# Optimization experiments

Measured on AMD Instinct MI355X. Metric: run time of the kernel, lower is better.

The kernel has to match this reference:

```python
import math
import jax, jax.numpy as jnp
from jax import lax

D_MODEL = 1024
BATCH = 8
SEQ = 8192
DEPTH = 2
DEC_BATCH = 32
DEC_SEQ = 16
PAST_LEN = 2048

CHUNK = 64
Q_BLOCK = 128
DA_HEADS = 8
DA_HEAD_DIM = 64
DA_K_ROW = 2 * DA_HEAD_DIM
DA_V_DIM = 2 * DA_HEAD_DIM
ROPE_DIM = DA_HEAD_DIM // 4
ROPE_THETA = 500000.0
GLA_HEADS = 4
GLA_DK = D_MODEL // 2 // GLA_HEADS
GLA_DV = D_MODEL // GLA_HEADS
GLA_RANK = 16
GLA_GATE_NORM = 16.0
D_FF = 2816
CONV_W = 3
EPS = 1e-6
DA_QK = DA_HEADS * 2 * DA_HEAD_DIM
DA_V = DA_HEADS * DA_V_DIM
GLA_QK = GLA_HEADS * GLA_DK
GLA_V = GLA_HEADS * GLA_DV
D_IN = 2 * DA_QK + DA_V + 2 * GLA_QK + 2 * GLA_V + GLA_RANK + 2 * D_MODEL


def _rmsnorm(x, w):
    xf = x.astype(jnp.float32)
    y = xf * lax.rsqrt(jnp.mean(xf * xf, axis=-1, keepdims=True) + EPS)
    return (y * w.astype(jnp.float32)).astype(x.dtype)


def _rope(x, pos):
    half = ROPE_DIM // 2
    inv = ROPE_THETA ** (-jnp.arange(half, dtype=jnp.float32) * 2.0 / ROPE_DIM)
    ang = pos.astype(jnp.float32)[:, None] * inv[None, :]
    cos = jnp.cos(ang)[None, :, None, None, :].astype(x.dtype)
    sin = jnp.sin(ang)[None, :, None, None, :].astype(x.dtype)
    x1 = x[..., :half]
    x2 = x[..., half:ROPE_DIM]
    return jnp.concatenate([x1 * cos - x2 * sin, x2 * cos + x1 * sin, x[..., ROPE_DIM:]], axis=-1)


def _diff_weights(s, lam):
    p = jax.nn.softmax(s, axis=-1)
    return p[:, :, 0] - lam * p[:, :, 1]


def _diff_attn_prompt(q, k, v, lam):
    B, S = q.shape[0], q.shape[1]
    nb = S // Q_BLOCK
    qb = jnp.moveaxis(q.reshape(B, nb, Q_BLOCK, DA_HEADS, 2, DA_HEAD_DIM), 1, 0)
    kpos = jnp.arange(S)
    vf = v.astype(jnp.float32)
    scale = DA_HEAD_DIM ** -0.5

    def block(args):
        qi, bi = args
        s = jnp.einsum('bqhcd,bkhcd->bhcqk', qi, k).astype(jnp.float32) * scale
        qpos = bi * Q_BLOCK + jnp.arange(Q_BLOCK)
        limit = (qpos // CHUNK + 1) * CHUNK
        mask = kpos[None, :] < limit[:, None]
        s = jnp.where(mask, s, -jnp.inf)
        w = _diff_weights(s, lam)
        return jnp.einsum('bhqk,bkhd->bqhd', w, vf)

    o = lax.map(block, (qb, jnp.arange(nb)))
    return jnp.moveaxis(o, 0, 1).reshape(B, S, DA_HEADS, DA_V_DIM)


def _diff_attn_sample(q, k_all, v_all, lam):
    s = jnp.einsum('bqhcd,bkhcd->bhcqk', q, k_all).astype(jnp.float32) * (DA_HEAD_DIM ** -0.5)
    w = _diff_weights(s, lam)
    return jnp.einsum('bhqk,bkhd->bqhd', w, v_all.astype(jnp.float32))


def _gla_chunk(S, inp):
    q, k, v, g = inp
    C = q.shape[2]
    b = jnp.cumsum(g, axis=2)
    o_inter = jnp.einsum('bhtk,bhkv->bhtv', q * jnp.exp(b), S)
    causal = jnp.tril(jnp.ones((C, C), dtype=bool))
    rel = b[:, :, :, None, :] - b[:, :, None, :, :]
    decay = jnp.exp(jnp.where(causal[:, :, None], rel, -jnp.inf))
    A = jnp.sum(q[:, :, :, None, :] * k[:, :, None, :, :] * decay, axis=-1)
    o = o_inter + jnp.einsum('bhts,bhsv->bhtv', A, v)
    b_last = b[:, :, -1:, :]
    S_new = (jnp.exp(b_last[:, :, 0, :])[..., None] * S
             + jnp.einsum('bhsk,bhsv->bhkv', k * jnp.exp(b_last - b), v))
    return S_new, o


def _gla(q, k, v, g, S0):
    B, H, L = q.shape[0], q.shape[1], q.shape[2]
    C = CHUNK if L % CHUNK == 0 else L
    n = L // C

    def split(t):
        return jnp.moveaxis(t.reshape(B, H, n, C, t.shape[-1]), 2, 0)

    S, o = lax.scan(_gla_chunk, S0, (split(q), split(k), split(v), split(g)))
    o = jnp.moveaxis(o, 0, 2).reshape(B, H, L, GLA_DV)
    return o, S


def _layer(x, pos, kv_past, S0, conv_past, li, w_in, w_gk2, b_gk2, lq1, lk1, lq2, lk2,
           da_norm_w, gla_norm_w, w_o, pre_mix_w, post_mix_w, pre_ffn_w, post_ffn_w,
           w_up, conv_w, conv_b, w_down):
    B, L = x.shape[0], x.shape[1]
    f32 = jnp.float32
    xn = _rmsnorm(x, pre_mix_w)
    proj = xn @ w_in
    sizes = (DA_QK, DA_QK, DA_V, GLA_QK, GLA_QK, GLA_V, GLA_V, GLA_RANK, D_MODEL)
    cuts = []
    acc = 0
    for sz in sizes:
        acc += sz
        cuts.append(acc)
    qa, ka, va, qg, kg, vg, rg, lr, ga, gb = jnp.split(proj, cuts, axis=-1)

    qa = _rope(qa.reshape(B, L, DA_HEADS, 2, DA_HEAD_DIM), pos)
    ka = _rope(ka.reshape(B, L, DA_HEADS, 2, DA_HEAD_DIM), pos)
    va = va.reshape(B, L, DA_HEADS, DA_V_DIM)
    lam_init = 0.8 - 0.6 * math.exp(-0.3 * li)
    lam = (jnp.exp(jnp.sum(lq1.astype(f32) * lk1.astype(f32)))
           - jnp.exp(jnp.sum(lq2.astype(f32) * lk2.astype(f32))) + lam_init)
    if kv_past is None:
        oa = _diff_attn_prompt(qa, ka, va, lam)
    else:
        k_past, v_past = kv_past
        P = k_past.shape[1]
        k_all = jnp.concatenate(
            [k_past.reshape(B, P, DA_HEADS, 2, DA_HEAD_DIM).astype(ka.dtype), ka], axis=1)
        v_all = jnp.concatenate([v_past.astype(va.dtype), va], axis=1)
        oa = _diff_attn_sample(qa, k_all, v_all, lam)
    oa = (_rmsnorm(oa, da_norm_w) * (1.0 - lam_init)).reshape(B, L, D_MODEL).astype(x.dtype)
    new_k = ka.reshape(B, L, DA_HEADS, DA_K_ROW)
    new_v = va

    def heads(t, d):
        return t.reshape(B, L, GLA_HEADS, d).transpose(0, 2, 1, 3).astype(f32)

    gk = jax.nn.log_sigmoid((lr @ w_gk2 + b_gk2).astype(f32)) / GLA_GATE_NORM
    og, S_new = _gla(heads(qg, GLA_DK) * (GLA_DK ** -0.5), heads(kg, GLA_DK),
                     heads(vg, GLA_DV), heads(gk, GLA_DK), S0.astype(f32))
    og = og.transpose(0, 2, 1, 3)
    og = _rmsnorm(og, gla_norm_w) * jax.nn.silu(rg.astype(f32)).reshape(B, L, GLA_HEADS, GLA_DV)
    ob = og.reshape(B, L, D_MODEL).astype(x.dtype)

    merged = jax.nn.sigmoid(ga) * oa + jax.nn.sigmoid(gb) * ob
    h = x + _rmsnorm(merged @ w_o, post_mix_w)

    hn = _rmsnorm(h, pre_ffn_w)
    u, g = jnp.split(hn @ w_up, [D_FF], axis=-1)
    gpad = jnp.concatenate([conv_past.astype(g.dtype), g], axis=1)
    gc = conv_b + sum(conv_w[j] * gpad[:, j:j + L] for j in range(CONV_W))
    ffn = (jax.nn.gelu(gc, approximate=True) * u) @ w_down
    out = h + _rmsnorm(ffn, post_ffn_w)
    return out, new_k, new_v, S_new, gpad[:, -(CONV_W - 1):]


def setup_inputs(seed: int = 0) -> dict:
    key = jax.random.key(seed)
    ks = jax.random.split(key, 32)
    nrm = jax.random.normal
    f32 = jnp.float32
    return {
        "x_prompt": nrm(ks[0], (BATCH, SEQ, D_MODEL), f32),
        "x_sample": nrm(ks[1], (DEC_BATCH, DEC_SEQ, D_MODEL), f32),
        "cache_k": nrm(ks[2], (DEPTH, DEC_BATCH, PAST_LEN, DA_HEADS, DA_K_ROW), f32),
        "cache_v": nrm(ks[3], (DEPTH, DEC_BATCH, PAST_LEN, DA_HEADS, DA_V_DIM), f32),
        "state_gla": nrm(ks[4], (DEPTH, DEC_BATCH, GLA_HEADS, GLA_DK, GLA_DV), f32),
        "state_conv": nrm(ks[5], (DEPTH, DEC_BATCH, CONV_W - 1, D_FF), f32),
        "w_in": nrm(ks[6], (DEPTH, D_MODEL, D_IN), f32) * D_MODEL ** -0.5,
        "w_gk2": nrm(ks[7], (DEPTH, GLA_RANK, GLA_QK), f32) * GLA_RANK ** -0.5,
        "b_gk2": nrm(ks[8], (DEPTH, GLA_QK), f32) * 0.1,
        "lambda_q1": nrm(ks[9], (DEPTH, DA_HEAD_DIM), f32) * 0.1,
        "lambda_k1": nrm(ks[10], (DEPTH, DA_HEAD_DIM), f32) * 0.1,
        "lambda_q2": nrm(ks[11], (DEPTH, DA_HEAD_DIM), f32) * 0.1,
        "lambda_k2": nrm(ks[12], (DEPTH, DA_HEAD_DIM), f32) * 0.1,
        "da_norm_w": 1.0 + 0.05 * nrm(ks[13], (DEPTH, DA_V_DIM), f32),
        "gla_norm_w": 1.0 + 0.05 * nrm(ks[14], (DEPTH, GLA_DV), f32),
        "w_o": nrm(ks[15], (DEPTH, D_MODEL, D_MODEL), f32) * D_MODEL ** -0.5,
        "pre_mix_w": 1.0 + 0.05 * nrm(ks[16], (DEPTH, D_MODEL), f32),
        "post_mix_w": 1.0 + 0.05 * nrm(ks[17], (DEPTH, D_MODEL), f32),
        "pre_ffn_w": 1.0 + 0.05 * nrm(ks[18], (DEPTH, D_MODEL), f32),
        "post_ffn_w": 1.0 + 0.05 * nrm(ks[19], (DEPTH, D_MODEL), f32),
        "w_up": nrm(ks[20], (DEPTH, D_MODEL, 2 * D_FF), f32) * D_MODEL ** -0.5,
        "conv_w": nrm(ks[21], (DEPTH, CONV_W, D_FF), f32) * CONV_W ** -0.5,
        "conv_b": nrm(ks[22], (DEPTH, D_FF), f32) * 0.02,
        "w_down": nrm(ks[23], (DEPTH, D_FF, D_MODEL), f32) * D_FF ** -0.5,
    }


def reference(x_prompt, x_sample, cache_k, cache_v, state_gla, state_conv,
              w_in, w_gk2, b_gk2, lambda_q1, lambda_k1, lambda_q2, lambda_k2,
              da_norm_w, gla_norm_w, w_o, pre_mix_w, post_mix_w, pre_ffn_w, post_ffn_w,
              w_up, conv_w, conv_b, w_down):
    B, S = x_prompt.shape[0], x_prompt.shape[1]
    L = x_sample.shape[1]
    P = cache_k.shape[2]
    pos_p = jnp.arange(S)
    pos_s = P + jnp.arange(L)
    hp, hs = x_prompt, x_sample
    kp_l, vp_l, sp_l, cp_l = [], [], [], []
    ks_l, vs_l, ss_l, cs_l = [], [], [], []
    for li in range(DEPTH):
        params = (w_in[li], w_gk2[li], b_gk2[li], lambda_q1[li], lambda_k1[li],
                  lambda_q2[li], lambda_k2[li], da_norm_w[li], gla_norm_w[li], w_o[li],
                  pre_mix_w[li], post_mix_w[li], pre_ffn_w[li], post_ffn_w[li],
                  w_up[li], conv_w[li], conv_b[li], w_down[li])
        S0_p = jnp.zeros((B, GLA_HEADS, GLA_DK, GLA_DV), jnp.float32)
        conv0_p = jnp.zeros((B, CONV_W - 1, D_FF), x_prompt.dtype)
        hp, kp, vp, sp, cp = _layer(hp, pos_p, None, S0_p, conv0_p, li, *params)
        hs, kn, vn, sn, cn = _layer(hs, pos_s, (cache_k[li], cache_v[li]),
                                    state_gla[li], state_conv[li], li, *params)
        kp_l.append(kp); vp_l.append(vp); sp_l.append(sp); cp_l.append(cp)
        ks_l.append(kn); vs_l.append(vn); ss_l.append(sn.astype(state_gla.dtype)); cs_l.append(cn)
    return (hp, hs,
            jnp.stack(kp_l), jnp.stack(vp_l), jnp.stack(sp_l), jnp.stack(cp_l),
            jnp.stack(ks_l), jnp.stack(vs_l), jnp.stack(ss_l), jnp.stack(cs_l))
```

## Files before the change

### kernel.hip

```cpp
#include <hip/hip_runtime.h>
#include <cstdio>
#include <cstdint>
#include <cmath>
__device__ __forceinline__ int opaque_tid() { int t = threadIdx.x; asm volatile("" : "+v"(t)); return t; }
namespace pg8 {
#define PG8_LAS __attribute__((address_space(3)))
typedef unsigned short bf16_t;
typedef short bf16x8 __attribute__((ext_vector_type(8)));
typedef float f32x4 __attribute__((ext_vector_type(4)));
typedef unsigned u32x4 __attribute__((ext_vector_type(4)));
constexpr int BM = 256, BK = 64, HALF = 128, HTB = HALF * BK * 2  , STAGE_BYTES = 8 * HTB, NXCD = 8, WGM = 8;

__host__ __device__ __forceinline__ int lds_byte(int r, int c) { const int st = (r >> 4) * 2 + (c >> 5), rr = r & 15, cc = c & 31, ob = rr * 64 + cc * 2; return st * 1024 + (ob ^ (((ob >> 9) & 1) << 5)); }
__host__ __device__ __forceinline__ void stage_rc(int b, int& R, int& C) { const int st = b / 1024, sb = b % 1024, swz = sb ^ (((sb >> 9) & 1) << 5); R = (st >> 1) * 16 + swz / 64; C = (st & 1) * 32 + (swz % 64) / 2; }
__host__ __device__ __forceinline__ int perm32(int rho) { const int n = rho >> 4, i = rho & 15; return 8 * (i >> 2) + 4 * n + (i & 3); }

struct Unit { int pm, pn, ko; };
struct Gemm { const __attribute__((address_space(1))) bf16_t* A; const __attribute__((address_space(1))) bf16_t* Bt; int M, N, K, ld; };

struct StaticOrder {
    int nM, nN, nwg, G, c;
    __host__ __device__ void init(int M, int N, int G_, int c_) { nM = M / BM; nN = N / BM; nwg = nM * nN; G = G_; c = c_; }
    __host__ __device__ bool next(int i, Unit& u) const {
        const long L = (long)i * G + c; if (L >= nwg) return false;
// ... 93 lines not shown
            PG8_BAR; PG8_WAIT_L(0); PG8_MMA(1, 0, At, B0); PG8_BAR; PG8_SCHED;
            PG8_STAGE(PG8_SB(1, 1), b3 + hstep, voffB);
            PG8_WAIT_V(6); PG8_BAR; PG8_MMA(1, 1, At, B1); PG8_BAR;
            }
        }
        if constexpr (ALIGN_EPI) { if (wr == 0) PG8_BAR; }
        if constexpr (!Epi::AFTER_DRAIN) { E(acc, cur, wr, wc, fr, fq); S.done(cur); }
        if (!has_next) break;
#pragma unroll
        for (int a = 0; a < 2; ++a)
#pragma unroll
            for (int b = 0; b < 2; ++b)
#pragma unroll
                for (int m = 0; m < 4; ++m)
#pragma unroll
                    for (int n = 0; n < 2; ++n) acc[a][b][m][n] = (f32x4){0.f, 0.f, 0.f, 0.f};
        cur = nxt; cA = nA; cB = nB; ++ui;
        if constexpr (ALIGN_EPI) { if (wr == 1) PG8_BAR; }
    }
    PG8_WAIT_V(0);
    if constexpr (!ALIGN_EPI) { if (wr == 0) PG8_BAR; }
    PG8_BAR;
    if constexpr (Epi::AFTER_DRAIN) { E.fused(acc, cur, wr, wc, fr, fq, lds, wid, lane); S.done(cur); }
#undef PG8_SA
#undef PG8_SB
#undef PG8_STAGE
#undef PG8_LDA
#undef PG8_LDB
#undef PG8_MMA
#undef PG8_WAIT_V
#undef PG8_WAIT_L
#undef PG8_BAR
#undef PG8_SCHED
}
}

#define GAS __attribute__((address_space(1)))
#define LAS __attribute__((address_space(3)))
typedef unsigned short bf16;
typedef short bf16x8 __attribute__((ext_vector_type(8)));
typedef short s16x4 __attribute__((ext_vector_type(4)));
typedef float f32x4 __attribute__((ext_vector_type(4)));
typedef float f32x2 __attribute__((ext_vector_type(2)));
typedef float f32x16 __attribute__((ext_vector_type(16)));
typedef unsigned u32x4 __attribute__((ext_vector_type(4)));
typedef unsigned u32x2 __attribute__((ext_vector_type(2)));

constexpr int DM = 1024, NB = 8, SEQ = 8192, DEPTH = 2, DB = 32, DL = 16, PAST = 2048;
constexpr int MP = NB * SEQ;
constexpr int MS = DB * DL;
constexpr int MT = MP + MS;
constexpr int DFF = 2816, DIN = 8208, NIN = 8704;
constexpr float EPS = 1e-6f;
constexpr float C2 = 0.125f * 1.4426950408889634f;
constexpr int NWAVES = 8;

constexpr size_t O_Y = 0;
constexpr size_t O_KP = (size_t)MT * DM;
constexpr size_t O_VP = O_KP + (size_t)DEPTH * MP * DM;
constexpr size_t O_GP = O_VP + (size_t)DEPTH * MP * DM;
constexpr size_t O_CP = O_GP + (size_t)DEPTH * NB * 4 * 128 * 256;
constexpr size_t O_KS = O_CP + (size_t)DEPTH * NB * 2 * DFF;
constexpr size_t O_VS = O_KS + (size_t)DEPTH * MS * DM;
constexpr size_t O_GS = O_VS + (size_t)DEPTH * MS * DM;
constexpr size_t O_CS = O_GS + (size_t)DEPTH * DB * 4 * 128 * 256;
constexpr size_t O_END = O_CS + (size_t)DEPTH * DB * 2 * DFF;

constexpr size_t MiB = 1u << 20, HMiB = 1u << 19;
constexpr size_t WS_CTL = 0, CTL_ZERO_BYTES = 1 * MiB;
constexpr size_t WS_ROPE = 1 * MiB;
constexpr size_t WS_DG = 1 * MiB + HMiB;
constexpr size_t WS_W = 2 * MiB;
constexpr size_t W_IN = 0, W_O = 17 * MiB, W_UP = 19 * MiB, W_DN = 30 * MiB, W_LAYER = 35 * MiB + HMiB;
constexpr size_t WS_SLOC = 74 * MiB;
constexpr size_t UB = (size_t)MT * DM * 2;
constexpr size_t WS_XN = 112 * MiB;
constexpr size_t WS_QA = WS_XN + UB, WS_KA = WS_QA + UB, WS_VA = WS_KA + UB, WS_QG = WS_VA + UB, WS_KG = WS_QG + UB / 2, WS_VG = WS_KG + UB / 2,
                 WS_RG = WS_VG + UB, WS_GK = WS_RG + UB, WS_GA = WS_GK + UB / 2, WS_GB = WS_GA + UB, WS_PEND = WS_GB + UB;
constexpr size_t WS_UG = WS_QA;
constexpr size_t WS_ACT = WS_UG + (size_t)MT * 5632 * 2;
constexpr size_t WS_TMP = WS_PEND;
constexpr size_t WS_OA = WS_TMP + 2 * UB;
constexpr size_t WS_PART = WS_OA + UB;
constexpr size_t WS_END = WS_PART + (size_t)11 * MS * DM * 4;
static_assert(WS_ACT + (size_t)MT * DFF * 2 <= WS_PEND, "ws overlay");
static_assert(WS_W + 2 * W_LAYER <= WS_SLOC && WS_SLOC + 32 * MiB <= WS_XN, "ws map");
constexpr int CW_BAR = 4096;

constexpr int RING_BYTES = 131072, MISC_OFF = RING_BYTES, LDS_BYTES = 147456;

__device__ __forceinline__ float bf2f(bf16 b) { return __uint_as_float((unsigned)b << 16); }
__device__ __forceinline__ float bflo(unsigned u) { return __uint_as_float(u << 16); }
__device__ __forceinline__ float bfhi(unsigned u) { return __uint_as_float(u & 0xffff0000u); }
typedef __bf16 bf16x2_t __attribute__((ext_vector_type(2)));
__device__ __forceinline__ unsigned pk2(float lo, float hi) { f32x2 v = {lo, hi}; bf16x2_t b = __builtin_convertvector(v, bf16x2_t); return __builtin_bit_cast(unsigned, b); }
__device__ __forceinline__ bf16 f2bf(float f) { return (bf16)(pk2(f, 0.f) & 0xffffu); }
template <int M> __device__ __forceinline__ float shx(float v) { return __int_as_float(__builtin_amdgcn_ds_swizzle(__float_as_int(v), 0x1F | (M << 10))); }
__device__ __forceinline__ float sum32x(float v) { auto r = __builtin_amdgcn_permlane32_swap(__float_as_uint(v), __float_as_uint(v), false, false); return __uint_as_float(r[0]) + __uint_as_float(r[1]); }
__device__ __forceinline__ float max32x(float v) { auto r = __builtin_amdgcn_permlane32_swap(__float_as_uint(v), __float_as_uint(v), false, false); return fmaxf(__uint_as_float(r[0]), __uint_as_float(r[1])); }
__device__ __forceinline__ float half_sum(float v) { v += shx<1>(v); v += shx<2>(v); v += shx<4>(v); v += shx<8>(v); v += shx<16>(v); return v; }
__device__ __forceinline__ float wave_sum(float v) { return sum32x(half_sum(v)); }
__device__ __forceinline__ float frcp(float x) { return __builtin_amdgcn_rcpf(x); }
__device__ __forceinline__ float frsq(float x) { return __builtin_amdgcn_rsqf(x); }
__device__ __forceinline__ float sigmoidf_(float x) { return frcp(1.0f + __expf(-x)); }
#define LDS_WAIT() asm volatile("s_waitcnt lgkmcnt(0)" ::: "memory")
#define VM_WAIT() asm volatile("s_waitcnt vmcnt(0)" ::: "memory")

struct EpiIn {
    static constexpr bool PERM = true, AFTER_DRAIN = false;
    GAS unsigned char* ws; GAS float* kout_p; GAS float* vout_p; GAS float* kout_s; GAS float* vout_s; const GAS float* rope; const GAS float* bgk;
    template <int KIND>
    __device__ __forceinline__ void run(const pg8::f32x4 (&acc)[2][2][4][2], GAS bf16* dst, int ldc, int tcol, GAS float* fout, int frow0, int row0, bool sample, int wc, int fq) const {
        const int colw = wc * 32 + 8 * fq;
        const bool ropew = (KIND <= 1) && ((wc & 1) == 0);
        const float sgn = (fq == 0) ? -1.f : ((fq == 1) ? 1.f : 0.f);
        const bool rl = (fq < 2);
        f32x4 b0 = {0.f, 0.f, 0.f, 0.f}, b1 = b0, b2 = b0, b3 = b0;
        if (KIND == 5) { b0 = *(const GAS f32x4*)(bgk + tcol + colw); b1 = *(const GAS f32x4*)(bgk + tcol + colw + 4); b2 = *(const GAS f32x4*)(bgk + tcol + 128 + colw); b3 = *(const GAS f32x4*)(bgk + tcol + 128 + colw + 4); }
#pragma unroll
        for (int ai = 0; ai < 2; ++ai)
#pragma unroll
            for (int m = 0; m < 4; ++m) {
                const int row = row0 + ai * 128 + m * 16;
                f32x4 cs0 = {1.f, 1.f, 1.f, 1.f}, cs1 = cs0, sn0 = {0.f, 0.f, 0.f, 0.f}, sn1 = sn0;
                if (KIND <= 1) { if (ropew) {
                    const int pos = sample ? (PAST + (row & 15)) : (row & (SEQ - 1));
                    const GAS f32x4* rp = (const GAS f32x4*)(rope + (size_t)pos * 16);
                    const f32x4 c0 = rp[0], c1 = rp[1], s0 = rp[2], s1 = rp[3];
#pragma unroll
                    for (int e = 0; e < 4; ++e) { cs0[e] = rl ? c0[e] : 1.f; cs1[e] = rl ? c1[e] : 1.f; sn0[e] = s0[e] * sgn; sn1[e] = s1[e] * sgn; }
                } }
#pragma unroll
                for (int bj = 0; bj < 2; ++bj) {
                    f32x4 v0 = acc[ai][bj][m][0], v1 = acc[ai][bj][m][1];
                    const int col = tcol + bj * 128 + colw;
                    if (KIND <= 1) { if (ropew) {
                        f32x4 o0, o1;
#pragma unroll
                        for (int e = 0; e < 4; ++e) { o0[e] = shx<16>(v0[e]); o1[e] = shx<16>(v1[e]); }
                        v0 = v0 * cs0 + o0 * sn0; v1 = v1 * cs1 + o1 * sn1;
                    } }
                    if (KIND == 1 || KIND == 2) {
                        GAS float* fo = fout + (size_t)(row - frow0) * 1024 + col;
                        __builtin_nontemporal_store(v0, (GAS f32x4*)fo); __builtin_nontemporal_store(v1, (GAS f32x4*)(fo + 4));
                    }
                    if (KIND == 0) { v0 = v0 * C2; v1 = v1 * C2; }
                    if (KIND == 3) { v0 = v0 * 0.08838834764831845f; v1 = v1 * 0.08838834764831845f; }
                    if (KIND == 5) {
                        const f32x4 ba = bj ? b2 : b0, bb = bj ? b3 : b1;
#pragma unroll
                        for (int e = 0; e < 4; ++e) {
                            float x = v0[e] + ba[e]; v0[e] = (fminf(x, 0.f) - __logf(1.f + __expf(-fabsf(x)))) * 0.0625f;
                            x = v1[e] + bb[e];       v1[e] = (fminf(x, 0.f) - __logf(1.f + __expf(-fabsf(x)))) * 0.0625f;
                        }
                    }
                    u32x4 w; w.x = pk2(v0[0], v0[1]); w.y = pk2(v0[2], v0[3]); w.z = pk2(v1[0], v1[1]); w.w = pk2(v1[2], v1[3]);
                    *(GAS u32x4*)(dst + (size_t)row * ldc + col) = w;
                }
            }
    }
    __device__ __forceinline__ void operator()(const pg8::f32x4 (&acc)[2][2][4][2], const pg8::Unit& u, int wr, int wc, int fr, int fq) const {
        const int pn = u.pn;
        const int row0 = u.pm * 256 + wr * 64 + fr;
        const bool sample = (u.pm >= 256);
        const int frow0 = sample ? MP : 0;
        if (pn < 4)       run<0>(acc, (GAS bf16*)(ws + WS_QA), 1024, pn * 256, nullptr, 0, row0, sample, wc, fq);
        else if (pn < 8)  run<1>(acc, (GAS bf16*)(ws + WS_KA), 1024, (pn - 4) * 256, sample ? kout_s : kout_p, frow0, row0, sample, wc, fq);
// ... 566 lines not shown
#pragma unroll
                for (int tb = 0; tb < 2; ++tb) { const bf16x8 a = *(const LAS bf16x8*)(lds + G_AM + (32 * tb + r32) * 144 + (16 * ss + 8 * hi) * 2);
                    o[tb] = MFMA32(a, vf[ss], o[tb]); }
        }
#pragma unroll
        for (int kb = 0; kb < 4; ++kb) {
#pragma unroll
            for (int g = 0; g < 4; ++g) { const f32x4 d4 = *(const LAS f32x4*)((LAS float*)(lds + G_DV) + 32 * kb + 8 * g + 4 * hi);
#pragma unroll
                for (int e = 0; e < 4; ++e) S[kb][4 * g + e] *= d4[e]; }
#pragma unroll
            for (int ss = 0; ss < 4; ++ss) { const bf16x8 a = *(const LAS bf16x8*)(lds + G_KDT + (32 * kb + r32) * 144 + (16 * ss + 8 * hi) * 2);
                S[kb] = MFMA32(a, vf[ss], S[kb]); }
        }
        if (FULL) {
            asm volatile("s_waitcnt lgkmcnt(0)\n\ts_barrier" ::: "memory");
            LAS float* OST = (LAS float*)lds;
#pragma unroll
            for (int tb = 0; tb < 2; ++tb)
#pragma unroll
                for (int r = 0; r < 16; ++r) OST[(32 * tb + crow(r, hi)) * 256 + 32 * w + r32] = o[tb][r];
            u32x4 erg[2], ega[2], egb[2], eoa[2];
            unsigned lo_e = (unsigned)((((MODE == 0) ? (tid >> 5) : ((tid >> 5) & 15)) * 1024 + 8 * (tid & 31)) * 2);
#define GLA_ELOADS(i0) do { asm volatile("" : "+v"(lo_e)); _Pragma("unroll") for (int i = 0; i < 2; ++i) { \
                const size_t ub = ((mc + ((MODE == 0) ? 16 * ((i0) + i) : 0)) * 1024 + h * 256) * 2; \
                erg[i] = *(const GAS u32x4*)((const GAS char*)P.RG + ub + lo_e); ega[i] = *(const GAS u32x4*)((const GAS char*)P.GA + ub + lo_e); \
                egb[i] = *(const GAS u32x4*)((const GAS char*)P.GB + ub + lo_e); eoa[i] = *(const GAS u32x4*)((const GAS char*)P.OA + ub + lo_e); } } while (0)
            GLA_ELOADS(0);
            asm volatile("s_waitcnt lgkmcnt(0)\n\ts_barrier" ::: "memory");
#pragma unroll
            for (int i0 = 0; i0 < 4; i0 += 2) {
#pragma unroll
              for (int i = 0; i < 2; ++i) {
                const int idx = tid + 512 * (i0 + i), t = idx >> 5, c8 = idx & 31;
                const f32x4 oa4 = *(const LAS f32x4*)(OST + t * 256 + 8 * c8), ob4 = *(const LAS f32x4*)(OST + t * 256 + 8 * c8 + 4);
                float ssq = (oa4.x * oa4.x + oa4.y * oa4.y) + (oa4.z * oa4.z + oa4.w * oa4.w) + (ob4.x * ob4.x + ob4.y * ob4.y) + (ob4.z * ob4.z + ob4.w * ob4.w);
                ssq = half_sum(ssq);
                const float rstd = frsq(ssq * (1.0f / 256.0f) + EPS);
                if (MODE == 0 || t < 16) {
                    const size_t off = (mc + t) * 1024 + h * 256 + 8 * c8;
                    const f32x4 gw0 = *(const GAS f32x4*)(P.gnw + 8 * c8), gw1 = *(const GAS f32x4*)(P.gnw + 8 * c8 + 4);
                    float ov[8] = {oa4.x, oa4.y, oa4.z, oa4.w, ob4.x, ob4.y, ob4.z, ob4.w}; float gwv[8] = {gw0.x, gw0.y, gw0.z, gw0.w, gw1.x, gw1.y, gw1.z, gw1.w};
                    float res[8];
#pragma unroll
                    for (int e = 0; e < 8; ++e) {
                        const unsigned ru = erg[i][e >> 1], gau = ega[i][e >> 1], gbu = egb[i][e >> 1], oau = eoa[i][e >> 1];
                        const float rv = (e & 1) ? bfhi(ru) : bflo(ru), gav = (e & 1) ? bfhi(gau) : bflo(gau), gbv = (e & 1) ? bfhi(gbu) : bflo(gbu), oav = (e & 1) ? bfhi(oau) : bflo(oau);
                        const float og = ov[e] * rstd * gwv[e] * (rv * sigmoidf_(rv));
                        res[e] = sigmoidf_(gav) * oav + sigmoidf_(gbv) * og;
                    }
                    u32x4 mo; mo.x = pk2(res[0], res[1]); mo.y = pk2(res[2], res[3]); mo.z = pk2(res[4], res[5]); mo.w = pk2(res[6], res[7]);
                    *(GAS u32x4*)(P.MG + off) = mo;
                }
              }
              if (i0 == 0) { asm volatile("" ::: "memory"); GLA_ELOADS(2); }
            }
#undef GLA_ELOADS
        }
        asm volatile("s_waitcnt lgkmcnt(0)\n\ts_barrier" ::: "memory");
    }
#undef GLA_LOADS
}
__device__ __forceinline__ void gla_store_state(GAS float* p, const f32x16 (&S)[4], int w, int r32, int hi) {
    unsigned off = (unsigned)(4 * hi * 256 + 32 * w + r32);
#pragma unroll
    for (int kb = 0; kb < 4; ++kb)
#pragma unroll
        for (int g4 = 0; g4 < 4; ++g4) {
#pragma unroll
            for (int e = 0; e < 4; ++e) p[off + e * 256] = S[kb][4 * g4 + e];
            off += 8 * 256; asm volatile("" : "+v"(off)); }
}
__device__ __forceinline__ void gla_load_state(const GAS float* p, f32x16 (&S)[4], int w, int r32, int hi) {
    unsigned off = (unsigned)(4 * hi * 256 + 32 * w + r32);
#pragma unroll
    for (int kb = 0; kb < 4; ++kb)
#pragma unroll
        for (int g4 = 0; g4 < 4; ++g4) {
#pragma unroll
            for (int e = 0; e < 4; ++e) S[kb][4 * g4 + e] = p[off + e * 256];
            off += 8 * 256; asm volatile("" : "+v"(off)); }
}

__device__ __forceinline__ void rowpass(const GAS bf16* tmp, const GAS float* part, int nks, const GAS float* xin_p, const GAS float* xin_s, GAS float* xout, const GAS float* wpost, const GAS float* wnext, GAS bf16* xn, int gw, int ngw, int lane) {
    for (int m = gw; m < MT; m += ngw) {
        const GAS u32x2* tr = (const GAS u32x2*)(tmp + (size_t)m * DM) + lane;
        const GAS float* xrow = (m < MP) ? xin_p + (size_t)m * DM : xin_s + (size_t)(m - MP) * DM;
        const GAS f32x4* xr = (const GAS f32x4*)xrow + lane;
        f32x4 tv[4], xv[4]; float s = 0.f;
#pragma unroll
        for (int j = 0; j < 4; ++j) {
            if (m < MP) { const u32x2 tb_ = tr[64 * j]; tv[j] = (f32x4){bflo(tb_.x), bfhi(tb_.x), bflo(tb_.y), bfhi(tb_.y)}; }
            else { f32x4 a_ = {0.f, 0.f, 0.f, 0.f}; for (int ks = 0; ks < nks; ++ks) a_ = a_ + *((const GAS f32x4*)(part + ((size_t)ks * MS + (m - MP)) * DM) + lane + 64 * j); tv[j] = a_; }
            xv[j] = xr[64 * j]; s += (tv[j].x * tv[j].x + tv[j].y * tv[j].y) + (tv[j].z * tv[j].z + tv[j].w * tv[j].w); }
        const float r1 = frsq(wave_sum(s) * (1.f / DM) + EPS);
        float s2 = 0.f;
#pragma unroll
        for (int j = 0; j < 4; ++j) { const f32x4 g = *((const GAS f32x4*)wpost + lane + 64 * j); xv[j] = xv[j] + tv[j] * r1 * g; s2 += (xv[j].x * xv[j].x + xv[j].y * xv[j].y) + (xv[j].z * xv[j].z + xv[j].w * xv[j].w); }
        GAS f32x4* orow = (GAS f32x4*)(xout + (size_t)m * DM) + lane;
#pragma unroll
        for (int j = 0; j < 4; ++j) orow[64 * j] = xv[j];
        if (xn) {
            const float r2 = frsq(wave_sum(s2) * (1.f / DM) + EPS);
            GAS u32x2* o8 = (GAS u32x2*)(xn + (size_t)m * DM) + lane;
#pragma unroll
            for (int j = 0; j < 4; ++j) { const f32x4 g = *((const GAS f32x4*)wnext + lane + 64 * j); u32x2 o; o.x = pk2(xv[j].x * r2 * g.x, xv[j].y * r2 * g.y); o.y = pk2(xv[j].z * r2 * g.z, xv[j].w * r2 * g.w); o8[64 * j] = o; }
        }
    }
}
__device__ __forceinline__ float gelu_tanh(float x) {
    const float u = 0.7978845608028654f * (x + 0.044715f * x * x * x);
    const float e = __expf(2.f * u);
    const float th = 1.f - 2.f * frcp(e + 1.f);
    return 0.5f * x * (1.f + th);
}
__device__ __forceinline__ void act_pass(const GAS bf16* UG, GAS bf16* ACT, const GAS float* convw, const GAS float* convb, const GAS float* sconv  ,
                                         GAS float* cout_p, GAS float* cout_s, int vcu, int G, int tid) {
    if (tid >= DFF / 8) return;
    const int c = tid * 8;
    float w0[8], w1[8], w2[8], cb[8];
#pragma unroll
    for (int e = 0; e < 8; ++e) { w0[e] = convw[c + e]; w1[e] = convw[DFF + c + e]; w2[e] = convw[2 * DFF + c + e]; cb[e] = convb[c + e]; }
    for (int strip = vcu; strip < MT / 16; strip += G) {
        const int m0 = strip * 16; const bool sample = (m0 >= MP);
        float gm2[8], gm1[8];
        if (sample) { const int b = (m0 - MP) >> 4; const GAS float* sc = sconv + (size_t)b * 2 * DFF + c;
#pragma unroll
            for (int e = 0; e < 8; ++e) { gm2[e] = sc[e]; gm1[e] = sc[DFF + e]; } }
        else if ((m0 & (SEQ - 1)) == 0) {
#pragma unroll
            for (int e = 0; e < 8; ++e) { gm2[e] = 0.f; gm1[e] = 0.f; } }
        else { const u32x4 a = *(const GAS u32x4*)(UG + (size_t)(m0 - 2) * 5632 + DFF + c), bq = *(const GAS u32x4*)(UG + (size_t)(m0 - 1) * 5632 + DFF + c);
#pragma unroll
            for (int e = 0; e < 4; ++e) { gm2[2 * e] = bflo(a[e]); gm2[2 * e + 1] = bfhi(a[e]); gm1[2 * e] = bflo(bq[e]); gm1[2 * e + 1] = bfhi(bq[e]); } }
#pragma unroll 4
        for (int i = 0; i < 16; ++i) {
            const size_t m = (size_t)m0 + i;
            const u32x4 uu = *(const GAS u32x4*)(UG + m * 5632 + c), gg = *(const GAS u32x4*)(UG + m * 5632 + DFF + c);
            float g0[8], res[8];
#pragma unroll
            for (int e = 0; e < 4; ++e) { g0[2 * e] = bflo(gg[e]); g0[2 * e + 1] = bfhi(gg[e]); }
#pragma unroll
            for (int e = 0; e < 8; ++e) { const float uv = (e & 1) ? bfhi(uu[e >> 1]) : bflo(uu[e >> 1]);
                const float gc = cb[e] + w0[e] * gm2[e] + w1[e] * gm1[e] + w2[e] * g0[e]; res[e] = gelu_tanh(gc) * uv; gm2[e] = gm1[e]; gm1[e] = g0[e]; }
            u32x4 o; o.x = pk2(res[0], res[1]); o.y = pk2(res[2], res[3]); o.z = pk2(res[4], res[5]); o.w = pk2(res[6], res[7]);
            *(GAS u32x4*)(ACT + m * DFF + c) = o;
        }
        if (sample) { const int b = (m0 - MP) >> 4; GAS float* co = cout_s + (size_t)b * 2 * DFF + c;
#pragma unroll
            for (int e = 0; e < 8; ++e) { co[e] = gm2[e]; co[DFF + e] = gm1[e]; } }
        else if ((m0 & (SEQ - 1)) == SEQ - 16) { const int b = m0 >> 13; GAS float* co = cout_p + (size_t)b * 2 * DFF + c;
#pragma unroll
            for (int e = 0; e < 8; ++e) { co[e] = gm2[e]; co[DFF + e] = gm1[e]; } }
    }
}

__device__ __forceinline__ void kv_out_rows(const GAS bf16* KA, const GAS bf16* VA, GAS float* kp, GAS float* vp, GAS float* ks, GAS float* vs, int r0, int r1, int wave, int lane) {
    for (int m = r0 + wave; m < r1; m += NWAVES) {
        const GAS u32x4* kr = (const GAS u32x4*)(KA + (size_t)m * DM) + 2 * lane; const GAS u32x4* vr = (const GAS u32x4*)(VA + (size_t)m * DM) + 2 * lane;
        const u32x4 k0 = kr[0], k1 = kr[1], v0 = vr[0], v1 = vr[1];
        GAS f32x4* ko = (GAS f32x4*)((m < MP ? kp + (size_t)m * DM : ks + (size_t)(m - MP) * DM)) + 4 * lane;
        GAS f32x4* vo = (GAS f32x4*)((m < MP ? vp + (size_t)m * DM : vs + (size_t)(m - MP) * DM)) + 4 * lane;
        __builtin_nontemporal_store(((f32x4){bflo(k0.x), bfhi(k0.x), bflo(k0.y), bfhi(k0.y)}), ko);     __builtin_nontemporal_store(((f32x4){bflo(k0.z), bfhi(k0.z), bflo(k0.w), bfhi(k0.w)}), ko + 1);
        __builtin_nontemporal_store(((f32x4){bflo(k1.x), bfhi(k1.x), bflo(k1.y), bfhi(k1.y)}), ko + 2); __builtin_nontemporal_store(((f32x4){bflo(k1.z), bfhi(k1.z), bflo(k1.w), bfhi(k1.w)}), ko + 3);
        __builtin_nontemporal_store(((f32x4){bflo(v0.x), bfhi(v0.x), bflo(v0.y), bfhi(v0.y)}), vo);     __builtin_nontemporal_store(((f32x4){bflo(v0.z), bfhi(v0.z), bflo(v0.w), bfhi(v0.w)}), vo + 1);
        __builtin_nontemporal_store(((f32x4){bflo(v1.x), bfhi(v1.x), bflo(v1.y), bfhi(v1.y)}), vo + 2); __builtin_nontemporal_store(((f32x4){bflo(v1.z), bfhi(v1.z), bflo(v1.w), bfhi(v1.w)}), vo + 3);
    }
}

__global__ void __launch_bounds__(NWAVES * 64, 2) mega_fwd(Args args) {
#define AIN(i) ((const GAS float*)args.in[i])
    extern __shared__ __attribute__((aligned(16))) unsigned char lds_raw[];
    LAS unsigned char* lds = (LAS unsigned char*)lds_raw;
    volatile LAS unsigned* MISC = (volatile LAS unsigned*)(lds + MISC_OFF);
    const int tid0 = threadIdx.x;
    const int G0 = gridDim.x; const int bx0 = blockIdx.x; const int vcu0 = (G0 % 8 == 0) ? (bx0 % 8) * (G0 / 8) + bx0 / 8 : bx0;
    GAS unsigned char* ws0 = (GAS unsigned char*)args.ws;
#define OPQ() GAS unsigned char* ws = ws0; GAS float* out = out0; asm volatile("" : "+s"(ws), "+s"(out)); int G = G0, bx = bx0, vcu = vcu0; asm volatile("" : "+s"(G), "+s"(bx), "+s"(vcu)); const int NGW = G * NWAVES; (void)NGW; (void)bx; const int tid = opaque_tid(), lane = tid & 63, wave = __builtin_amdgcn_readfirstlane(tid >> 6), gw = vcu * NWAVES + wave; (void)gw; (void)lane
#define GRID_BAR() xcd_barrier_ni(bar.bar, bar.x, bar.st)
    for (int u = tid0; u < (LDS_BYTES - MISC_OFF) / 4; u += NWAVES * 64) ((LAS unsigned*)(lds + MISC_OFF))[u] = 0u;
    __syncthreads();
    XcdBarrier bar = xcd_barrier_post((unsigned*)args.ws + CW_BAR, MISC + 8);
    (void)args.ph_lo;
#ifndef PHMASK
#define PHMASK 0xfffff
#endif
#define IN(k) true
#define EN(i) ((PHMASK >> (i)) & 1)
#ifndef REPMASK
#define REPMASK 0
#endif
// ... 46 lines not shown
          for (int rep = 0; rep < ((REP(2) && li == 0) ? 2 : 1); ++rep) {
            float lam, onem;
            { const float a = wave_sum(AIN(I_LQ1)[li * 64 + lane] * AIN(I_LK1)[li * 64 + lane]), c = wave_sum(AIN(I_LQ2)[li * 64 + lane] * AIN(I_LK2)[li * 64 + lane]);
              const float lam_init = 0.8f - 0.6f * expf(-0.3f * (float)li); lam = expf(a) - expf(c) + lam_init; onem = 1.0f - lam_init; }
            const GAS bf16* QA = (const GAS bf16*)(ws + WS_QA); const GAS bf16* KA = (const GAS bf16*)(ws + WS_KA); const GAS bf16* VA = (const GAS bf16*)(ws + WS_VA);
            const GAS float* nw = AIN(I_DANW) + li * 128;
            for (int rp = 0; rp < ((REP(10) && li == 0) ? 2 : 1); ++rp)
            if (EN(10)) for (int un = vcu; un < DB * 8; un += G)
                attn_unit<1>(lds, QA, KA, VA, (GAS bf16*)(ws + WS_OA), AIN(I_CK) + (size_t)li * DB * PAST * DM, AIN(I_CV) + (size_t)li * DB * PAST * DM, un >> 3, un & 7, 0, lam, onem, nw);
            for (int rp = 0; rp < ((REP(11) && li == 0) ? 2 : 1); ++rp)
            if (EN(11)) for (int it = vcu; it < 256; it += G) {
                GlaP P{(const GAS bf16*)(ws + WS_QG), (const GAS bf16*)(ws + WS_KG), (const GAS bf16*)(ws + WS_VG), (const GAS bf16*)(ws + WS_GK), nullptr, nullptr, nullptr, nullptr, nullptr, nullptr};
                f32x16 S[4];
#pragma unroll
                for (int kb = 0; kb < 4; ++kb)
#pragma unroll
                    for (int r = 0; r < 16; ++r) S[kb][r] = 0.f;
                float ds0 = 0.f, ds1 = 0.f;
                const int bh = it >> 3, grp = it & 7;
                gla_run<false, 0>(lds, P, (size_t)(bh >> 2) * SEQ + grp * 1024, bh & 3, 16, S, ds0, ds1);
                gla_store_state((GAS float*)(ws + WS_SLOC) + (size_t)it * 32768, S, wave, lane & 31, lane >> 5);
                if (wave == 0) { GAS float* dg = (GAS float*)(ws + WS_DG) + it * 128 + 2 * lane; dg[0] = __expf(ds0); dg[1] = __expf(ds1); }
            }
            if (EN(12)) for (int pi = vcu; pi < 2048; pi += G) {
                const int bh = (pi % 256) >> 2, s = (pi & 3) + 4 * (pi / 256);
                attn_prompt_unit(lds, QA, KA, VA, (GAS bf16*)(ws + WS_OA), bh >> 3, bh & 7, 63 - s, lam, onem, nw);
                attn_prompt_unit(lds, QA, KA, VA, (GAS bf16*)(ws + WS_OA), bh >> 3, bh & 7, s, lam, onem, nw);
            }
            GRID_BAR();
          }
        }
        if (EN(3) && IN(pb + 2)) { OPQ(); GAS unsigned char* wl = ws + WS_W + (size_t)li * W_LAYER; GAS bf16* const XN = (GAS bf16*)(ws + WS_XN); const GAS float* rope = (const GAS float*)(ws + WS_ROPE);
          for (int rep = 0; rep < ((REP(3) && li == 0) ? 2 : 1); ++rep) {
            GlaP P{(const GAS bf16*)(ws + WS_QG), (const GAS bf16*)(ws + WS_KG), (const GAS bf16*)(ws + WS_VG), (const GAS bf16*)(ws + WS_GK), (const GAS bf16*)(ws + WS_RG), (const GAS bf16*)(ws + WS_GA), (const GAS bf16*)(ws + WS_GB),
                   (const GAS bf16*)(ws + WS_OA), (GAS bf16*)(ws + WS_QA), AIN(I_GLANW) + li * 256};
            const int r32 = lane & 31, hh = lane >> 5;
            if (EN(13)) for (int it = vcu; it < 256; it += G) {
                const int bh = it >> 3, grp = it & 7;
                f32x16 S[4];
#pragma unroll
                for (int kb = 0; kb < 4; ++kb)
#pragma unroll
                    for (int r = 0; r < 16; ++r) S[kb][r] = 0.f;
                for (int j = 0; j < (NOFOLD ? 0 : grp); ++j) {
                    const GAS float* dg = (const GAS float*)(ws + WS_DG) + (size_t)(bh * 8 + j) * 128 + 4 * hh; const GAS float* sl = (const GAS float*)(ws + WS_SLOC) + (size_t)(bh * 8 + j) * 32768;
                    unsigned off = (unsigned)(4 * hh * 256 + 32 * wave + r32);
#pragma unroll
                    for (int kb = 0; kb < 4; ++kb)
#pragma unroll
                        for (int g4 = 0; g4 < 4; ++g4) { const f32x4 d4 = *(const GAS f32x4*)(dg + 32 * kb + 8 * g4);
#pragma unroll
                            for (int e = 0; e < 4; ++e) S[kb][4 * g4 + e] = S[kb][4 * g4 + e] * d4[e] + sl[off + e * 256];
                            off += 8 * 256; asm volatile("" : "+v"(off)); }
                }
                float ds0 = 0.f, ds1 = 0.f;
                gla_run<true, 0>(lds, P, (size_t)(bh >> 2) * SEQ + grp * 1024, bh & 3, 16, S, ds0, ds1);
                if (grp == 7) gla_store_state(out + O_GP + ((size_t)li * 32 + bh) * 32768, S, wave, r32, hh);
            }
            if (EN(14)) for (int it = vcu; it < DB * 4; it += G) {
                const int b = it >> 2, h = it & 3;
                const GAS float* s0 = AIN(I_SG) + ((size_t)li * DB * 4 + it) * 32768;
                f32x16 S[4];
                gla_load_state(s0, S, wave, r32, hh);
                float ds0 = 0.f, ds1 = 0.f;
                gla_run<true, 1>(lds, P, (size_t)MP + b * 16, h, 1, S, ds0, ds1);
                gla_store_state(out + O_GS + ((size_t)li * DB * 4 + it) * 32768, S, wave, r32, hh);
            }
            GRID_BAR();
          }
        }
        if (EN(4) && IN(pb + 3)) { OPQ(); GAS unsigned char* wl = ws + WS_W + (size_t)li * W_LAYER; GAS bf16* const XN = (GAS bf16*)(ws + WS_XN); const GAS float* rope = (const GAS float*)(ws + WS_ROPE);
          for (int rep = 0; rep < ((REP(4) && li == 0) ? 2 : 1); ++rep) {
            pg8::Gemm g{(const GAS pg8::bf16_t*)(ws + WS_QA), (const GAS pg8::bf16_t*)(wl + W_O), MP, DM, DM, DM}; pg8::StaticOrder S; S.init(MP, DM, G, bx);
            EpiB16 E{(GAS bf16*)(ws + WS_TMP), DM};
            pg8::gemm_phase<EpiB16, pg8::StaticOrder, true, true>(lds, g, S, E);
            { pg8::Gemm g2{(const GAS pg8::bf16_t*)(ws + WS_QA), (const GAS pg8::bf16_t*)(wl + W_O), MT, DM, 256, DM}; SplitOrder S2{G, bx, DM / 256, 256};
              EpiPart E2{(GAS float*)(ws + WS_PART), 256};
              pg8::gemm_phase<EpiPart, SplitOrder, true, true>(lds, g2, S2, E2); }
            GRID_BAR();
          }
        }
        if (EN(5) && IN(pb + 4)) { OPQ(); GAS unsigned char* wl = ws + WS_W + (size_t)li * W_LAYER; GAS bf16* const XN = (GAS bf16*)(ws + WS_XN); const GAS float* rope = (const GAS float*)(ws + WS_ROPE);
          for (int rep = 0; rep < ((REP(5) && li == 0) ? 2 : 1); ++rep) {
            rowpass((const GAS bf16*)(ws + WS_TMP), (const GAS float*)(ws + WS_PART), DM / 256, li == 0 ? AIN(I_XP) : out, li == 0 ? AIN(I_XS) : out + (size_t)MP * DM, out,
                    AIN(I_POSTMIX) + li * DM, AIN(I_PREFFN) + li * DM, XN, gw, NGW, lane);
            GRID_BAR();
          }
        }
        if (EN(6) && IN(pb + 5)) { OPQ(); GAS unsigned char* wl = ws + WS_W + (size_t)li * W_LAYER; GAS bf16* const XN = (GAS bf16*)(ws + WS_XN); const GAS float* rope = (const GAS float*)(ws + WS_ROPE);
          for (int rep = 0; rep < ((REP(6) && li == 0) ? 2 : 1); ++rep) {
            pg8::Gemm g{(const GAS pg8::bf16_t*)XN, (const GAS pg8::bf16_t*)(wl + W_UP), MT, 2 * DFF, DM, DM}; pg8::StaticOrder S; S.init(MT, 2 * DFF, G, bx);
            EpiB16 E{(GAS bf16*)(ws + WS_UG), 2 * DFF};
            pg8::gemm_phase<EpiB16, pg8::StaticOrder, true, true>(lds, g, S, E);
            GRID_BAR();
          }
        }
        if (EN(7) && IN(pb + 6)) { OPQ(); GAS unsigned char* wl = ws + WS_W + (size_t)li * W_LAYER; GAS bf16* const XN = (GAS bf16*)(ws + WS_XN); const GAS float* rope = (const GAS float*)(ws + WS_ROPE);
          for (int rep = 0; rep < ((REP(7) && li == 0) ? 2 : 1); ++rep) {
            act_pass((const GAS bf16*)(ws + WS_UG), (GAS bf16*)(ws + WS_ACT), AIN(I_CONVW) + (size_t)li * 3 * DFF, AIN(I_CONVB) + (size_t)li * DFF, AIN(I_SC) + (size_t)li * DB * 2 * DFF,
                     out + O_CP + (size_t)li * NB * 2 * DFF, out + O_CS + (size_t)li * DB * 2 * DFF, vcu, G, tid);
            GRID_BAR();
          }
        }
        if (EN(8) && IN(pb + 7)) { OPQ(); GAS unsigned char* wl = ws + WS_W + (size_t)li * W_LAYER; GAS bf16* const XN = (GAS bf16*)(ws + WS_XN); const GAS float* rope = (const GAS float*)(ws + WS_ROPE);
          for (int rep = 0; rep < ((REP(8) && li == 0) ? 2 : 1); ++rep) {
            pg8::Gemm g{(const GAS pg8::bf16_t*)(ws + WS_ACT), (const GAS pg8::bf16_t*)(wl + W_DN), MP, DM, DFF, DFF}; pg8::StaticOrder S; S.init(MP, DM, G, bx);
            EpiB16 E{(GAS bf16*)(ws + WS_TMP), DM};
            pg8::gemm_phase<EpiB16, pg8::StaticOrder, true, true>(lds, g, S, E);
            { pg8::Gemm g2{(const GAS pg8::bf16_t*)(ws + WS_ACT), (const GAS pg8::bf16_t*)(wl + W_DN), MT, DM, 256, DFF}; SplitOrder S2{G, bx, DFF / 256, 256};
              EpiPart E2{(GAS float*)(ws + WS_PART), 256};
              pg8::gemm_phase<EpiPart, SplitOrder, true, true>(lds, g2, S2, E2); }
            GRID_BAR();
          }
        }
        if (EN(9) && IN(pb + 8)) { OPQ(); GAS unsigned char* wl = ws + WS_W + (size_t)li * W_LAYER; GAS bf16* const XN = (GAS bf16*)(ws + WS_XN); const GAS float* rope = (const GAS float*)(ws + WS_ROPE);
            const bool more = (li + 1 < DEPTH);
            rowpass((const GAS bf16*)(ws + WS_TMP), (const GAS float*)(ws + WS_PART), DFF / 256, out, out + (size_t)MP * DM, out, AIN(I_POSTFFN) + li * DM, more ? AIN(I_PREMIX) + (li + 1) * DM : nullptr, more ? XN : nullptr, gw, NGW, lane);
            if (more) GRID_BAR();
        }
    }
#undef IN
}

extern "C" void kernel_launch(void* const* d_in, const int* in_sizes, int n_in, void* d_out, int out_size, void* d_ws, size_t ws_size, hipStream_t stream) {
    static int grid = 0;
    if (grid == 0) {
        if (n_in != 24 || (size_t)out_size != O_END || ws_size < WS_END) { fprintf(stderr, "kernel_launch: unexpected shapes: n_in %d out %d (want %zu) ws %zu (want %zu)\n", n_in, out_size, (size_t)O_END, ws_size, (size_t)WS_END); grid = -1; return; }
        int dev = 0, cus = 0, per_cu = 0;
        if (hipGetDevice(&dev) != hipSuccess || hipDeviceGetAttribute(&cus, hipDeviceAttributeMultiprocessorCount, dev) != hipSuccess) { grid = -1; return; }
        if (hipFuncSetAttribute((const void*)mega_fwd, hipFuncAttributeMaxDynamicSharedMemorySize, LDS_BYTES) != hipSuccess) { fprintf(stderr, "kernel_launch: hipFuncSetAttribute failed\n"); grid = -1; return; }
        if (hipOccupancyMaxActiveBlocksPerMultiprocessor(&per_cu, (const void*)mega_fwd, NWAVES * 64, LDS_BYTES) != hipSuccess || per_cu < 1) { fprintf(stderr, "kernel_launch: occupancy query reports %d\n", per_cu); }
        (void)hipGetLastError();
        grid = cus;
    }
    if (grid < 0) return;
    if (hipMemsetAsync((char*)d_ws + WS_CTL, 0, CTL_ZERO_BYTES, stream) != hipSuccess) return;
    Args a{};
    for (int i = 0; i < 24; ++i) a.in[i] = (const float*)d_in[i];
    a.out = (float*)d_out; a.ws = (unsigned char*)d_ws;
    for (int i = 0; i < 8; ++i) a.inv_freq[i] = (float)pow(500000.0, -(double)i / 8.0);
    a.ph_lo = 0; a.ph_hi = 1000;
    hipLaunchKernelGGL(mega_fwd, dim3(grid), dim3(NWAVES * 64), LDS_BYTES, stream, a);
}
```

Baseline: 11.27 ms.

## Keep residual stream in bf16 workspace and prefetch next row in rowpass

Result: faster. 10.82 ms (-4.0%).

```diff
diff --git a/kernel.hip b/kernel.hip
--- a/kernel.hip
+++ b/kernel.hip
@@ -199,7 +199,8 @@
 constexpr size_t WS_TMP = WS_PEND;
 constexpr size_t WS_OA = WS_TMP + 2 * UB;
 constexpr size_t WS_PART = WS_OA + UB;
-constexpr size_t WS_END = WS_PART + (size_t)11 * MS * DM * 4;
+constexpr size_t WS_RS = WS_PART + (size_t)11 * MS * DM * 4;
+constexpr size_t WS_END = WS_RS + UB;
 static_assert(WS_ACT + (size_t)MT * DFF * 2 <= WS_PEND, "ws overlay");
 static_assert(WS_W + 2 * W_LAYER <= WS_SLOC && WS_SLOC + 32 * MiB <= WS_XN, "ws map");
 constexpr int CW_BAR = 4096;
@@ -932,31 +933,49 @@
             off += 8 * 256; asm volatile("" : "+v"(off)); }
 }
 
-__device__ __forceinline__ void rowpass(const GAS bf16* tmp, const GAS float* part, int nks, const GAS float* xin_p, const GAS float* xin_s, GAS float* xout, const GAS float* wpost, const GAS float* wnext, GAS bf16* xn, int gw, int ngw, int lane) {
-    for (int m = gw; m < MT; m += ngw) {
-        const GAS u32x2* tr = (const GAS u32x2*)(tmp + (size_t)m * DM) + lane;
-        const GAS float* xrow = (m < MP) ? xin_p + (size_t)m * DM : xin_s + (size_t)(m - MP) * DM;
-        const GAS f32x4* xr = (const GAS f32x4*)xrow + lane;
+template <int XIN, int XOUT>
+__device__ __forceinline__ void rowpass(const GAS bf16* tmp, const GAS float* part, int nks, const GAS float* xin_p, const GAS float* xin_s, const GAS bf16* rs_in, GAS float* xout, GAS bf16* rs_out,
+                                        const GAS float* wpost, const GAS float* wnext, GAS bf16* xn, int gw, int ngw, int lane) {
+    f32x4 gp[4], gn[4];
+#pragma unroll
+    for (int j = 0; j < 4; ++j) { gp[j] = *((const GAS f32x4*)wpost + lane + 64 * j); gn[j] = xn ? *((const GAS f32x4*)wnext + lane + 64 * j) : (f32x4){0.f, 0.f, 0.f, 0.f}; }
+    u32x2 tq[4], tq_n[4]; f32x4 xq[4], xq_n[4]; u32x2 xb[4], xb_n[4];
+#define RP_LOAD(mm, T, XF, XB) do { \
+        if ((mm) < MP) { const GAS u32x2* tr_ = (const GAS u32x2*)(tmp + (size_t)(mm) * DM) + lane; _Pragma("unroll") for (int j = 0; j < 4; ++j) T[j] = tr_[64 * j]; } \
+        if (XIN == 0) { const GAS f32x4* xr_ = (const GAS f32x4*)(((mm) < MP) ? xin_p + (size_t)(mm) * DM : xin_s + (size_t)((mm) - MP) * DM) + lane; _Pragma("unroll") for (int j = 0; j < 4; ++j) XF[j] = xr_[64 * j]; } \
+        else { const GAS u32x2* xr_ = (const GAS u32x2*)(rs_in + (size_t)(mm) * DM) + lane; _Pragma("unroll") for (int j = 0; j < 4; ++j) XB[j] = xr_[64 * j]; } } while (0)
+    int m = gw;
+    if (m < MT) RP_LOAD(m, tq, xq, xb);
+    for (; m < MT; m += ngw) {
+        const int mn = m + ngw;
+        if (mn < MT) RP_LOAD(mn, tq_n, xq_n, xb_n);
         f32x4 tv[4], xv[4]; float s = 0.f;
 #pragma unroll
         for (int j = 0; j < 4; ++j) {
-            if (m < MP) { const u32x2 tb_ = tr[64 * j]; tv[j] = (f32x4){bflo(tb_.x), bfhi(tb_.x), bflo(tb_.y), bfhi(tb_.y)}; }
+            if (m < MP) tv[j] = (f32x4){bflo(tq[j].x), bfhi(tq[j].x), bflo(tq[j].y), bfhi(tq[j].y)};
             else { f32x4 a_ = {0.f, 0.f, 0.f, 0.f}; for (int ks = 0; ks < nks; ++ks) a_ = a_ + *((const GAS f32x4*)(part + ((size_t)ks * MS + (m - MP)) * DM) + lane + 64 * j); tv[j] = a_; }
-            xv[j] = xr[64 * j]; s += (tv[j].x * tv[j].x + tv[j].y * tv[j].y) + (tv[j].z * tv[j].z + tv[j].w * tv[j].w); }
+            xv[j] = (XIN == 0) ? xq[j] : (f32x4){bflo(xb[j].x), bfhi(xb[j].x), bflo(xb[j].y), bfhi(xb[j].y)};
+            s += (tv[j].x * tv[j].x + tv[j].y * tv[j].y) + (tv[j].z * tv[j].z + tv[j].w * tv[j].w); }
         const float r1 = frsq(wave_sum(s) * (1.f / DM) + EPS);
         float s2 = 0.f;
 #pragma unroll
-        for (int j = 0; j < 4; ++j) { const f32x4 g = *((const GAS f32x4*)wpost + lane + 64 * j); xv[j] = xv[j] + tv[j] * r1 * g; s2 += (xv[j].x * xv[j].x + xv[j].y * xv[j].y) + (xv[j].z * xv[j].z + xv[j].w * xv[j].w); }
-        GAS f32x4* orow = (GAS f32x4*)(xout + (size_t)m * DM) + lane;
-#pragma unroll
-        for (int j = 0; j < 4; ++j) orow[64 * j] = xv[j];
+        for (int j = 0; j < 4; ++j) { xv[j] = xv[j] + tv[j] * r1 * gp[j]; s2 += (xv[j].x * xv[j].x + xv[j].y * xv[j].y) + (xv[j].z * xv[j].z + xv[j].w * xv[j].w); }
+        if (XOUT == 0) { GAS f32x4* orow = (GAS f32x4*)(xout + (size_t)m * DM) + lane;
+#pragma unroll
+            for (int j = 0; j < 4; ++j) orow[64 * j] = xv[j]; }
+        else { GAS u32x2* orow = (GAS u32x2*)(rs_out + (size_t)m * DM) + lane;
+#pragma unroll
+            for (int j = 0; j < 4; ++j) { u32x2 o; o.x = pk2(xv[j].x, xv[j].y); o.y = pk2(xv[j].z, xv[j].w); orow[64 * j] = o; } }
         if (xn) {
             const float r2 = frsq(wave_sum(s2) * (1.f / DM) + EPS);
             GAS u32x2* o8 = (GAS u32x2*)(xn + (size_t)m * DM) + lane;
 #pragma unroll
-            for (int j = 0; j < 4; ++j) { const f32x4 g = *((const GAS f32x4*)wnext + lane + 64 * j); u32x2 o; o.x = pk2(xv[j].x * r2 * g.x, xv[j].y * r2 * g.y); o.y = pk2(xv[j].z * r2 * g.z, xv[j].w * r2 * g.w); o8[64 * j] = o; }
-        }
-    }
+            for (int j = 0; j < 4; ++j) { const f32x4 g = gn[j]; u32x2 o; o.x = pk2(xv[j].x * r2 * g.x, xv[j].y * r2 * g.y); o.y = pk2(xv[j].z * r2 * g.z, xv[j].w * r2 * g.w); o8[64 * j] = o; }
+        }
+#pragma unroll
+        for (int j = 0; j < 4; ++j) { tq[j] = tq_n[j]; xq[j] = xq_n[j]; xb[j] = xb_n[j]; }
+    }
+#undef RP_LOAD
 }
 __device__ __forceinline__ float gelu_tanh(float x) {
     const float u = 0.7978845608028654f * (x + 0.044715f * x * x * x);
@@ -1169,8 +1188,9 @@
         }
         if (EN(5) && IN(pb + 4)) { OPQ(); GAS unsigned char* wl = ws + WS_W + (size_t)li * W_LAYER; GAS bf16* const XN = (GAS bf16*)(ws + WS_XN); const GAS float* rope = (const GAS float*)(ws + WS_ROPE);
           for (int rep = 0; rep < ((REP(5) && li == 0) ? 2 : 1); ++rep) {
-            rowpass((const GAS bf16*)(ws + WS_TMP), (const GAS float*)(ws + WS_PART), DM / 256, li == 0 ? AIN(I_XP) : out, li == 0 ? AIN(I_XS) : out + (size_t)MP * DM, out,
-                    AIN(I_POSTMIX) + li * DM, AIN(I_PREFFN) + li * DM, XN, gw, NGW, lane);
+            { const GAS bf16* tmp_ = (const GAS bf16*)(ws + WS_TMP); const GAS float* part_ = (const GAS float*)(ws + WS_PART); GAS bf16* rs_ = (GAS bf16*)(ws + WS_RS);
+              if (li == 0) rowpass<0, 1>(tmp_, part_, DM / 256, AIN(I_XP), AIN(I_XS), nullptr, nullptr, rs_, AIN(I_POSTMIX) + li * DM, AIN(I_PREFFN) + li * DM, XN, gw, NGW, lane);
+              else         rowpass<1, 1>(tmp_, part_, DM / 256, nullptr, nullptr, rs_, nullptr, rs_, AIN(I_POSTMIX) + li * DM, AIN(I_PREFFN) + li * DM, XN, gw, NGW, lane); }
             GRID_BAR();
           }
         }
@@ -1202,7 +1222,9 @@
         }
         if (EN(9) && IN(pb + 8)) { OPQ(); GAS unsigned char* wl = ws + WS_W + (size_t)li * W_LAYER; GAS bf16* const XN = (GAS bf16*)(ws + WS_XN); const GAS float* rope = (const GAS float*)(ws + WS_ROPE);
             const bool more = (li + 1 < DEPTH);
-            rowpass((const GAS bf16*)(ws + WS_TMP), (const GAS float*)(ws + WS_PART), DFF / 256, out, out + (size_t)MP * DM, out, AIN(I_POSTFFN) + li * DM, more ? AIN(I_PREMIX) + (li + 1) * DM : nullptr, more ? XN : nullptr, gw, NGW, lane);
+            { const GAS bf16* tmp_ = (const GAS bf16*)(ws + WS_TMP); const GAS float* part_ = (const GAS float*)(ws + WS_PART); GAS bf16* rs_ = (GAS bf16*)(ws + WS_RS);
+              if (more) rowpass<1, 1>(tmp_, part_, DFF / 256, nullptr, nullptr, rs_, nullptr, rs_, AIN(I_POSTFFN) + li * DM, AIN(I_PREMIX) + (li + 1) * DM, XN, gw, NGW, lane);
+              else      rowpass<1, 0>(tmp_, part_, DFF / 256, nullptr, nullptr, rs_, out, nullptr, AIN(I_POSTFFN) + li * DM, nullptr, nullptr, gw, NGW, lane); }
             if (more) GRID_BAR();
         }
     }
```
